# Kernel tuning notes

Measured on AMD Instinct MI355X. Metric: run time of the kernel, lower is better.

## Reference

```python
"""Hybrid bidirectional encoder trunk of DEPTH layers. Each layer:
  1. macaron half-step SwiGLU FFN (residual weight 1/2)
  2. parallel head-group token mixing on one normalised, adaLN-modulated input:
     one combined input projection whose columns are split among
       - 4 FNet Fourier heads (Re of 2-D DFT over positions x head channels, then a linear map)
       - 4 differential-attention heads (two softmax maps per head, rotary q/k, learned lambda,
         per-head RMS sub-norm scaled by (1 - lambda_init)), dense over all positions, swept in
         128-query blocks
       - 4 multi-scale centred mean-pooling groups (windows 2/4/8/16, cumulative-sum form, minus
         the token, per-group linear map, per-channel scale)
     group outputs are concatenated and passed through one output projection
  3. macaron half-step SwiGLU FFN (residual weight 1/2)
Every sub-layer uses sandwich RMSNorm (pre and post) and adaLN shift/scale/gate from c.

Inputs:  x (BATCH, SEQ, D_MODEL) f32, c (BATCH, D_MODEL) f32, positions (SEQ,) int32,
         per-layer parameters stacked on a leading DEPTH axis.
Output:  (BATCH, SEQ, D_MODEL)
"""
import math
import jax, jax.numpy as jnp
from jax import lax

D_MODEL = 1024
BATCH = 8
SEQ = 4096
DEPTH = 2

D_MIX = D_MODEL
D_FOURIER = D_MIX // 4
N_FOURIER_HEADS = 4
FOURIER_HEAD_DIM = D_FOURIER // N_FOURIER_HEADS
D_DIFF = D_MIX // 2
N_DIFF_HEADS = 4
DIFF_HEAD_DIM = D_DIFF // (2 * N_DIFF_HEADS)
DIFF_V_DIM = 2 * DIFF_HEAD_DIM
D_POOL = D_MIX - D_FOURIER - D_DIFF
POOL_WINDOWS = (2, 4, 8, 16)
N_POOL_GROUPS = len(POOL_WINDOWS)
POOL_GROUP_DIM = D_POOL // N_POOL_GROUPS
D_IN_PROJ = D_FOURIER + 3 * D_DIFF + D_POOL
D_FF = ((8 * D_MODEL // 3 + 127) // 128) * 128
N_SUBLAYERS = 3
ROPE_THETA = 10000.0
Q_BLOCK = 128
NORM_EPS = 1e-6
SUBLN_EPS = 1e-5
MACARON_WEIGHT = 0.5


def rms_norm(x, g, eps=NORM_EPS):
    xf = x.astype(jnp.float32)
    y = xf * lax.rsqrt(jnp.mean(xf * xf, axis=-1, keepdims=True) + eps)
    return (y * g.astype(jnp.float32)).astype(x.dtype)


def modulate(h, shift, scale):
    return h * (1 + scale[:, None, :]) + shift[:, None, :]


def rope_tables(positions):
    inv = 1.0 / (ROPE_THETA ** (jnp.arange(0, DIFF_HEAD_DIM, 2, dtype=jnp.float32) / DIFF_HEAD_DIM))
    ang = positions.astype(jnp.float32)[:, None] * inv[None, :]
    ang = jnp.concatenate([ang, ang], axis=-1)
    return jnp.cos(ang), jnp.sin(ang)


def apply_rope(t, cos, sin):
    t1, t2 = jnp.split(t, 2, axis=-1)
    rot = jnp.concatenate([-t2, t1], axis=-1)
    return (t * cos[None, :, None, :] + rot * sin[None, :, None, :]).astype(t.dtype)


def swiglu(h, w_gu, w_down):
    g, u = jnp.split(h @ w_gu, 2, axis=-1)
    return (jax.nn.silu(g) * u) @ w_down


def fourier_mixer(u, w_f):
    B, S, _ = u.shape
    uh = u.reshape(B, S, N_FOURIER_HEADS, FOURIER_HEAD_DIM).astype(jnp.float32)
    f = jnp.fft.fft2(uh, axes=(1, 3), norm="ortho").real
    return f.reshape(B, S, D_FOURIER).astype(u.dtype) @ w_f


def diff_attention(q, k, v, lam, lambda_init, g_subln, cos, sin):
    B, S, _ = q.shape
    H, d = N_DIFF_HEADS, DIFF_HEAD_DIM
    q = apply_rope(q.reshape(B, S, 2 * H, d), cos, sin)
    k = apply_rope(k.reshape(B, S, 2 * H, d), cos, sin)
    q = q.reshape(B, S, H, 2, d).transpose(0, 2, 3, 1, 4)
    k = k.reshape(B, S, H, 2, d).transpose(0, 2, 3, 1, 4)
    v = v.reshape(B, S, H, DIFF_V_DIM).transpose(0, 2, 1, 3)
    nblk = S // Q_BLOCK
    qb = q.reshape(B, H, 2, nblk, Q_BLOCK, d).transpose(3, 0, 1, 2, 4, 5)
    scale = d ** -0.5

    def block(q_blk):
        s = jnp.einsum('bhmqd,bhmkd->bhmqk', q_blk, k).astype(jnp.float32) * scale
        p = jax.nn.softmax(s, axis=-1)
        a = p[:, :, 0] - lam * p[:, :, 1]
        return jnp.einsum('bhqk,bhkv->bhqv', a.astype(v.dtype), v)

    o = lax.map(block, qb)
    o = o.transpose(1, 0, 3, 2, 4).reshape(B, S, H, DIFF_V_DIM)
    o = rms_norm(o, g_subln, SUBLN_EPS) * (1.0 - lambda_init)
    return o.reshape(B, S, D_DIFF)


def pool_mixer(u, w_pool, pool_scale):
    B, S, _ = u.shape
    uf = u.astype(jnp.float32)
    pos = jnp.arange(S)
    outs = []
    for g, w in enumerate(POOL_WINDOWS):
        xg = uf[..., g * POOL_GROUP_DIM:(g + 1) * POOL_GROUP_DIM]
        half = w // 2
        xp = jnp.pad(xg, ((0, 0), (half + 1, half), (0, 0)))
        cs = jnp.cumsum(xp, axis=1)
        win_sum = cs[:, w:w + S] - cs[:, 0:S]
        count = (jnp.minimum(pos + half, S) - jnp.maximum(pos - half, 0)).astype(jnp.float32)
        outs.append(win_sum / count[None, :, None] - xg)
    pooled = jnp.stack(outs, axis=2)
    y = jnp.einsum('bsgc,gcd->bsgd', pooled.astype(u.dtype), w_pool).reshape(B, S, D_POOL)
    return y * pool_scale


def setup_inputs(seed: int = 0) -> dict:
    key = jax.random.key(seed)
    ks = jax.random.split(key, 20)
    L, D = DEPTH, D_MODEL

    def dense(k, shape, fan_in):
        return jax.random.normal(k, shape, jnp.float32) * (fan_in ** -0.5)

    def noise(k, shape, s):
        return s * jax.random.normal(k, shape, jnp.float32)

    return {
        "x": jax.random.normal(ks[0], (BATCH, SEQ, D), jnp.float32),
        "c": jax.random.normal(ks[1], (BATCH, D), jnp.float32),
        "positions": jnp.arange(SEQ, dtype=jnp.int32),
        "w_ada": dense(ks[2], (L, D, N_SUBLAYERS * 3 * D), D),
        "b_ada": noise(ks[3], (L, N_SUBLAYERS * 3 * D), 0.01),
        "g_pre": 1.0 + noise(ks[4], (L, N_SUBLAYERS, D), 0.02),
        "g_post": 1.0 + noise(ks[5], (L, N_SUBLAYERS, D), 0.02),
        "w_ff_gu": dense(ks[6], (L, 2, D, 2 * D_FF), D),
        "w_ff_down": dense(ks[7], (L, 2, D_FF, D), D_FF),
        "w_in": dense(ks[8], (L, D, D_IN_PROJ), D),
        "w_fourier": dense(ks[9], (L, D_FOURIER, D_FOURIER), D_FOURIER),
        "lambda_q1": noise(ks[10], (L, DIFF_HEAD_DIM), 0.1),
        "lambda_k1": noise(ks[11], (L, DIFF_HEAD_DIM), 0.1),
        "lambda_q2": noise(ks[12], (L, DIFF_HEAD_DIM), 0.1),
        "lambda_k2": noise(ks[13], (L, DIFF_HEAD_DIM), 0.1),
        "g_subln": 1.0 + noise(ks[14], (L, DIFF_V_DIM), 0.02),
        "w_pool": dense(ks[15], (L, N_POOL_GROUPS, POOL_GROUP_DIM, POOL_GROUP_DIM), POOL_GROUP_DIM),
        "pool_scale": 1.0 + noise(ks[16], (L, D_POOL), 0.1),
        "w_out": dense(ks[17], (L, D_MIX, D), D_MIX),
    }


def reference(x, c, positions, w_ada, b_ada, g_pre, g_post, w_ff_gu, w_ff_down, w_in,
              w_fourier, lambda_q1, lambda_k1, lambda_q2, lambda_k2, g_subln, w_pool,
              pool_scale, w_out):
    B = x.shape[0]
    D = D_MODEL
    cos, sin = rope_tables(positions)
    c_act = jax.nn.silu(c)
    splits = [D_FOURIER, D_FOURIER + D_DIFF, D_FOURIER + 2 * D_DIFF, D_FOURIER + 3 * D_DIFF]
    for l in range(DEPTH):
        ada = (c_act @ w_ada[l] + b_ada[l]).reshape(B, N_SUBLAYERS, 3, D)
        shift, scale, gate = ada[:, :, 0], ada[:, :, 1], ada[:, :, 2]

        h = modulate(rms_norm(x, g_pre[l, 0]), shift[:, 0], scale[:, 0])
        y = swiglu(h, w_ff_gu[l, 0], w_ff_down[l, 0])
        x = x + MACARON_WEIGHT * gate[:, 0][:, None, :] * rms_norm(y, g_post[l, 0])

        h = modulate(rms_norm(x, g_pre[l, 1]), shift[:, 1], scale[:, 1])
        proj = h @ w_in[l]
        u_f, q, k, v, u_p = jnp.split(proj, splits, axis=-1)
        lambda_init = 0.8 - 0.6 * math.exp(-0.3 * l)
        lam = (jnp.exp(jnp.sum(lambda_q1[l].astype(jnp.float32) * lambda_k1[l].astype(jnp.float32)))
               - jnp.exp(jnp.sum(lambda_q2[l].astype(jnp.float32) * lambda_k2[l].astype(jnp.float32)))
               + lambda_init)
        y_f = fourier_mixer(u_f, w_fourier[l])
        y_d = diff_attention(q, k, v, lam, lambda_init, g_subln[l], cos, sin)
        y_p = pool_mixer(u_p, w_pool[l], pool_scale[l])
        y = jnp.concatenate([y_f, y_d, y_p], axis=-1) @ w_out[l]
        x = x + gate[:, 1][:, None, :] * rms_norm(y, g_post[l, 1])

        h = modulate(rms_norm(x, g_pre[l, 2]), shift[:, 2], scale[:, 2])
        y = swiglu(h, w_ff_gu[l, 1], w_ff_down[l, 1])
        x = x + MACARON_WEIGHT * gate[:, 2][:, None, :] * rms_norm(y, g_post[l, 2])
    return x
```

## Files before the change

### kernel.hip

```cpp
#include <hip/hip_runtime.h>
#include <hip/hip_cooperative_groups.h>
#include <cstdio>
#include <cstdint>
namespace cg = cooperative_groups;
namespace pg8 {
#define PG8_LAS __attribute__((address_space(3)))
typedef unsigned short bf16_t;
typedef short bf16x8 __attribute__((ext_vector_type(8)));
typedef float f32x4 __attribute__((ext_vector_type(4)));
typedef unsigned u32x4 __attribute__((ext_vector_type(4)));
constexpr int BM = 256, BK = 64, HALF = 128, HTB = HALF * BK * 2  , STAGE_BYTES = 8 * HTB, NXCD = 8, WGM = 8;

__host__ __device__ __forceinline__ int lds_byte(int r, int c) { const int st = (r >> 4) * 2 + (c >> 5), rr = r & 15, cc = c & 31, ob = rr * 64 + cc * 2; return st * 1024 + (ob ^ (((ob >> 9) & 1) << 5)); }
__host__ __device__ __forceinline__ void stage_rc(int b, int& R, int& C) { const int st = b / 1024, sb = b % 1024, swz = sb ^ (((sb >> 9) & 1) << 5); R = (st >> 1) * 16 + swz / 64; C = (st & 1) * 32 + (swz % 64) / 2; }
__host__ __device__ __forceinline__ int perm32(int rho) { const int n = rho >> 4, i = rho & 15; return 8 * (i >> 2) + 4 * n + (i & 3); }

struct Unit { int pm, pn; };
struct Gemm { const bf16_t* A; const bf16_t* Bt; int M, N, K; };

struct StaticOrder {
    int nM, nN, nwg, G, c;
    __host__ __device__ void init(int M, int N, int G_, int c_) { nM = M / BM; nN = N / BM; nwg = nM * nN; G = G_; c = c_; }
    __host__ __device__ bool next(int i, Unit& u) const {
        const long L = (long)i * G + c; if (L >= nwg) return false;
// ... 150 lines not shown
        PG8_WAIT_V(4); PG8_BAR;
        PG8_STAGE(PG8_SB(1, 0), cB + kstep, voffB); PG8_STAGE(PG8_SA(1, 0), cA + kstep, voffA); PG8_STAGE(PG8_SB(1, 1), cB + hstep + kstep, voffB);
        PG8_WAIT_V(6); PG8_BAR;
    }
    for (;;) {
        const bool has_next = S.next(ui + 1, nxt);
        const char* nA = has_next ? (const char*)g.A + (size_t)nxt.pm * tstep : cA; const char* nB = has_next ? (const char*)g.Bt + (size_t)nxt.pn * tstep : cB;
        for (int t = 0; t < nt; t += 2) {
            const bool last = (t == nt - 2);
            const char* a1 = cA + (size_t)(t + 1) * kstep;
            const char* a2 = last ? nA : cA + (size_t)(t + 2) * kstep; const char* b2 = last ? nB : cB + (size_t)(t + 2) * kstep;
            const char* a3 = a2 + kstep; const char* b3 = b2 + kstep;
            if (last && has_next) S.a_ready(nxt);
            if constexpr (SP2) {
            PG8_LDB(B0, 0, 0); PG8_LDB(B1, 0, 1); PG8_SCHED; PG8_LDA(At, 0, 0); PG8_STAGE(PG8_SA(1, 1), a1 + hstep, voffA);
            PG8_WAIT_V(8); PG8_WAIT_L(0); PG8_BAR; PG8_MMA(0, 0, At, B0); PG8_MMA(0, 1, At, B1); PG8_BAR; PG8_SCHED;
            PG8_LDA(At, 0, 1); PG8_STAGE(PG8_SB(0, 0), b2, voffB); PG8_STAGE(PG8_SB(0, 1), b2 + hstep, voffB); PG8_STAGE(PG8_SA(0, 0), a2, voffA);
            PG8_WAIT_V(8); PG8_WAIT_L(0); PG8_BAR; PG8_MMA(1, 0, At, B0); PG8_MMA(1, 1, At, B1); PG8_BAR; PG8_SCHED;
            PG8_LDB(B0, 1, 0); PG8_LDB(B1, 1, 1); PG8_SCHED; PG8_LDA(At, 1, 0); PG8_STAGE(PG8_SA(0, 1), a2 + hstep, voffA);
            PG8_WAIT_V(8); PG8_WAIT_L(0); PG8_BAR; PG8_MMA(0, 0, At, B0); PG8_MMA(0, 1, At, B1); PG8_BAR; PG8_SCHED;
            PG8_LDA(At, 1, 1); PG8_STAGE(PG8_SB(1, 0), b3, voffB); PG8_STAGE(PG8_SB(1, 1), b3 + hstep, voffB); PG8_STAGE(PG8_SA(1, 0), a3, voffA);
            PG8_WAIT_V(8); PG8_WAIT_L(0); PG8_BAR; PG8_MMA(1, 0, At, B0); PG8_MMA(1, 1, At, B1); PG8_BAR; PG8_SCHED;
            } else {
            PG8_LDB(B0, 0, 0); PG8_SCHED; PG8_LDA(At, 0, 0); PG8_STAGE(PG8_SA(1, 1), a1 + hstep, voffA);
            PG8_WAIT_L(8); PG8_BAR; PG8_WAIT_L(0); PG8_MMA(0, 0, At, B0); PG8_BAR; PG8_SCHED;
            PG8_LDB(B1, 0, 1); PG8_STAGE(PG8_SB(0, 0), b2, voffB);
            PG8_BAR; PG8_WAIT_L(0); PG8_MMA(0, 1, At, B1); PG8_BAR;
            PG8_LDA(At, 0, 1); PG8_STAGE(PG8_SA(0, 0), a2, voffA);
            PG8_BAR; PG8_WAIT_L(0); PG8_MMA(1, 0, At, B0); PG8_BAR; PG8_SCHED;
            PG8_STAGE(PG8_SB(0, 1), b2 + hstep, voffB);
            PG8_WAIT_V(6); PG8_BAR; PG8_MMA(1, 1, At, B1); PG8_BAR;
            PG8_LDB(B0, 1, 0); PG8_SCHED; PG8_LDA(At, 1, 0); PG8_STAGE(PG8_SA(0, 1), a2 + hstep, voffA);
            PG8_WAIT_L(8); PG8_BAR; PG8_WAIT_L(0); PG8_MMA(0, 0, At, B0); PG8_BAR; PG8_SCHED;
            PG8_LDB(B1, 1, 1); PG8_STAGE(PG8_SB(1, 0), b3, voffB);
            PG8_BAR; PG8_WAIT_L(0); PG8_MMA(0, 1, At, B1); PG8_BAR;
            PG8_LDA(At, 1, 1); PG8_STAGE(PG8_SA(1, 0), a3, voffA);
            PG8_BAR; PG8_WAIT_L(0); PG8_MMA(1, 0, At, B0); PG8_BAR; PG8_SCHED;
            PG8_STAGE(PG8_SB(1, 1), b3 + hstep, voffB);
            PG8_WAIT_V(6); PG8_BAR; PG8_MMA(1, 1, At, B1); PG8_BAR;
            }
        }
        if constexpr (ALIGN_EPI) { if (wr == 0) PG8_BAR; }
        if constexpr (!Epi::AFTER_DRAIN) { E(acc, cur, wr, wc, fr, fq); S.done(cur); }
        if (!has_next) break;
#pragma unroll
        for (int a = 0; a < 2; ++a)
#pragma unroll
            for (int b = 0; b < 2; ++b)
#pragma unroll
                for (int m = 0; m < 4; ++m)
#pragma unroll
                    for (int n = 0; n < 2; ++n) acc[a][b][m][n] = (f32x4){0.f, 0.f, 0.f, 0.f};
        cur = nxt; cA = nA; cB = nB; ++ui;
        if constexpr (ALIGN_EPI) { if (wr == 1) PG8_BAR; }
    }
    PG8_WAIT_V(0);
    if constexpr (!ALIGN_EPI) { if (wr == 0) PG8_BAR; }
    PG8_BAR;
    if constexpr (Epi::AFTER_DRAIN) { E.fused(acc, cur, wr, wc, fr, fq, lds, wid, lane); S.done(cur); }
#undef PG8_SA
#undef PG8_SB
#undef PG8_STAGE
#undef PG8_LDA
#undef PG8_LDB
#undef PG8_MMA
#undef PG8_WAIT_V
#undef PG8_WAIT_L
#undef PG8_BAR
#undef PG8_SCHED
}
}

#define LAS __attribute__((address_space(3)))
typedef unsigned short bf16_t;
typedef float f32x4 __attribute__((ext_vector_type(4)));
typedef float f32x16 __attribute__((ext_vector_type(16)));
typedef unsigned u32x4 __attribute__((ext_vector_type(4)));
typedef unsigned u32x2 __attribute__((ext_vector_type(2)));
typedef short bf16x8 __attribute__((ext_vector_type(8)));

constexpr int DM = 1024, NB = 8, SEQ = 4096, NTOK = NB * SEQ, DEPTH = 2, DFF = 2816, NGU = 2 * DFF, NIN = 2304, NQKP = 1280;
constexpr int NWAVES = 8, NTHREADS = 512;
constexpr size_t MiB = 1u << 20;
constexpr size_t WS_WGU = 0, WS_WD = 44 * MiB, WS_WIN = 66 * MiB, WS_WOUT = 75 * MiB, WS_DFT = 80 * MiB, WS_ADA = 144 * MiB, WS_ROPE = 145 * MiB, WS_SCAL = 146 * MiB,
                 WS_HY = 148 * MiB, WS_BIG = 212 * MiB, WS_QKP = WS_BIG, WS_VT = 292 * MiB, WS_FT = 324 * MiB, WS_MIX = 356 * MiB, WS_END = 420 * MiB;
constexpr int LDS_BYTES = 147456;

using pg8::cvt_pk_bf16;
__device__ __forceinline__ float bf2f(unsigned short b) { return __uint_as_float((unsigned)b << 16); }
__device__ __forceinline__ float wave_sum(float v) {
#pragma unroll
    for (int o = 1; o < 64; o <<= 1) v += __shfl_xor(v, o);
    return v;
}
#define LDS_WAIT() asm volatile("s_waitcnt lgkmcnt(0)" ::: "memory")

struct Args {
    const float* x; const float* c; const int* pos; const float* w_ada; const float* b_ada; const float* g_pre; const float* g_post;
    const float* w_gu; const float* w_down; const float* w_in; const float* w_f; const float* lq1; const float* lk1; const float* lq2; const float* lk2;
    const float* g_subln; const float* w_pool; const float* pool_scale; const float* w_out;
    float* out; unsigned char* ws; int ph_lo, ph_hi;
};

__device__ __forceinline__ void tr_item(const float* W, int ldw, int k0, int n0, bf16_t* WT, int ldt, int dbase, int dmul, float scale, LAS float* scr, int lane) {
#pragma unroll 8
    for (int i = 0; i < 32; ++i) { const int kk = 2 * i + (lane >> 5); scr[kk * 33 + (lane & 31)] = W[(size_t)(k0 + kk) * ldw + n0 + (lane & 31)]; }
    LDS_WAIT(); asm volatile("" ::: "memory");
    const int c = lane & 7;
#pragma unroll
    for (int j = 0; j < 4; ++j) { const int n = (lane >> 3) + 8 * j; const LAS float* s = scr + (8 * c) * 33 + n;
        u32x4 o; o.x = cvt_pk_bf16(s[0 * 33] * scale, s[1 * 33] * scale); o.y = cvt_pk_bf16(s[2 * 33] * scale, s[3 * 33] * scale);
        o.z = cvt_pk_bf16(s[4 * 33] * scale, s[5 * 33] * scale); o.w = cvt_pk_bf16(s[6 * 33] * scale, s[7 * 33] * scale);
        *(u32x4*)(WT + (size_t)(dbase + n * dmul) * ldt + k0 + 8 * c) = o; }
    LDS_WAIT(); asm volatile("" ::: "memory");
}

__device__ __forceinline__ void fold_apply(const float* Wsrc, int ncon, const LAS float* M, bf16_t* dst, int tid) {
#pragma unroll 1
    for (int i = 0; i < 2; ++i) { const int k = tid + 512 * i; float acc[16];
#pragma unroll
        for (int j = 0; j < 16; ++j) acc[j] = 0.f;
        const float* wr = Wsrc + (size_t)k * 2048;
#pragma unroll 1
        for (int hc = 0; hc < ncon; hc += 4) { const f32x4 w4 = *(const f32x4*)(wr + hc);
#pragma unroll
            for (int e = 0; e < 4; ++e) { const LAS f32x4* mp = (const LAS f32x4*)(M + (hc + e) * 16);
#pragma unroll
                for (int q = 0; q < 4; ++q) { const f32x4 mv = mp[q]; acc[4 * q] += w4[e] * mv[0]; acc[4 * q + 1] += w4[e] * mv[1]; acc[4 * q + 2] += w4[e] * mv[2]; acc[4 * q + 3] += w4[e] * mv[3]; } } }
#pragma unroll
        for (int j = 0; j < 16; ++j) dst[(size_t)j * 1024 + k] = (bf16_t)(cvt_pk_bf16(acc[j], 0.f) & 0xffffu); }
}

__device__ __forceinline__ void prologue(const Args& a, LAS unsigned char* lds, int G, int bid) {
    const int tid = threadIdx.x, lane = tid & 63, wave = __builtin_amdgcn_readfirstlane(tid >> 6);
    unsigned char* ws = a.ws;
    bf16_t* WGU = (bf16_t*)(ws + WS_WGU); bf16_t* WD = (bf16_t*)(ws + WS_WD); bf16_t* WIN = (bf16_t*)(ws + WS_WIN); bf16_t* WOUT = (bf16_t*)(ws + WS_WOUT);
    for (int it = bid; it < 384; it += G) {
        LAS float* Mf = (LAS float*)lds;
        if (it < 64) {
            const int l = it >> 5, part = (it >> 4) & 1, j0 = (it & 15) * 16;
            const float* wf = a.w_f + (size_t)l * 256 * 256;
#pragma unroll 1
            for (int i = 0; i < 8; ++i) { const int e = tid + 512 * i, hc = e >> 4, jj = e & 15, h = hc >> 6, cc = hc & 63; float s = 0.f;
#pragma unroll 4
                for (int cp = 0; cp < 64; ++cp) { const float rev = (float)((cc * cp) & 63) * (1.0f / 64.0f);
                    const float t = part ? __builtin_amdgcn_sinf(rev) : __builtin_amdgcn_cosf(rev);
                    s += t * wf[(size_t)(h * 64 + cp) * 256 + j0 + jj]; }
                Mf[hc * 16 + jj] = s * (1.0f / 512.0f); }
            __syncthreads();
            fold_apply(a.w_in + (size_t)l * 1024 * 2048, 256, Mf, WIN + ((size_t)l * NIN + 1280 + part * 256 + j0) * 1024, tid);
            __syncthreads();
        } else if (it < 96) {
            const int r = it - 64, l = r >> 4, g = (r >> 2) & 3, d0 = (r & 3) * 16;
            for (int e = tid; e < 1024; e += 512) { const int cc = e >> 4, dd = e & 15;
                Mf[e] = a.w_pool[(((size_t)l * 4 + g) * 64 + cc) * 64 + d0 + dd] * a.pool_scale[l * 256 + g * 64 + d0 + dd]; }
            __syncthreads();
            fold_apply(a.w_in + (size_t)l * 1024 * 2048 + 1792 + g * 64, 64, Mf, WIN + ((size_t)l * NIN + 1024 + g * 64 + d0) * 1024, tid);
            __syncthreads();
        } else {
            const int r = it - 96, l = r / 144, j0 = (r % 144) * 64;
            LAS float* cact = (LAS float*)lds;
            LAS float* red = (LAS float*)(lds + 32768);
            for (int e = tid; e < 8192; e += 512) { const float v = a.c[e]; cact[e] = v / (1.0f + __expf(-v)); }
            __syncthreads();
            const int col = tid & 63, kg = tid >> 6; float acc[8];
#pragma unroll
            for (int b = 0; b < 8; ++b) acc[b] = 0.f;
// ... 53 lines not shown
            const double rv = (double)ang * 0.15915494309189535; const double fr = rv - __builtin_rint(rv); const float f = (float)fr;
            rope[e * 2] = __builtin_amdgcn_cosf(f); rope[e * 2 + 1] = __builtin_amdgcn_sinf(f); }
        if (gt < 2) { const int l = (int)gt; float s1 = 0.f, s2 = 0.f;
            for (int i = 0; i < 64; ++i) { s1 += a.lq1[l * 64 + i] * a.lk1[l * 64 + i]; s2 += a.lq2[l * 64 + i] * a.lk2[l * 64 + i]; }
            const float li = 0.8f - 0.6f * __expf(-0.3f * (float)l);
            float* sc = (float*)(ws + WS_SCAL); sc[2 * l] = __expf(s1) - __expf(s2) + li; sc[2 * l + 1] = 1.0f - li; }
    }
}

template <bool HAS_Y, bool HAS_NORM>
__device__ __forceinline__ void thin_phase(const Args& a, const float* xsrc, int lpost, int sub_post, float wres, int lpre, int sub_pre, int G, int bid) {
    int tid_ = threadIdx.x; asm volatile("" : "+v"(tid_));
    const int tid = tid_, lane = tid & 63, wave = tid >> 6;
    const float* ada = (const float*)(a.ws + WS_ADA); bf16_t* HY = (bf16_t*)(a.ws + WS_HY);
    for (int rb = bid * NWAVES + wave; rb < NTOK / 16; rb += G * NWAVES) {
        const int row0 = rb * 16, b = row0 >> 12;
        f32x4 cg_[4], gs[4], sh[4];
#pragma unroll
        for (int j = 0; j < 4; ++j) { const int col = 4 * (lane + 64 * j);
            if (HAS_Y) { const f32x4 gate = *(const f32x4*)(ada + ((size_t)(lpost * 8 + b) * 9 + sub_post * 3 + 2) * 1024 + col);
                const f32x4 gp = *(const f32x4*)(a.g_post + (size_t)(lpost * 3 + sub_post) * 1024 + col); cg_[j] = gate * gp * wres; }
            if (HAS_NORM) { const f32x4 gpre = *(const f32x4*)(a.g_pre + (size_t)(lpre * 3 + sub_pre) * 1024 + col);
                const f32x4 scl = *(const f32x4*)(ada + ((size_t)(lpre * 8 + b) * 9 + sub_pre * 3 + 1) * 1024 + col);
                sh[j] = *(const f32x4*)(ada + ((size_t)(lpre * 8 + b) * 9 + sub_pre * 3 + 0) * 1024 + col); gs[j] = gpre * (scl + 1.0f); } }
#pragma unroll 2
        for (int rr = 0; rr < 16; ++rr) { const size_t ro = (size_t)(row0 + rr) * 1024;
            f32x4 x[4];
#pragma unroll
            for (int j = 0; j < 4; ++j) x[j] = *(const f32x4*)(xsrc + ro + 4 * (lane + 64 * j));
            if (HAS_Y) { f32x4 y[4]; float ss = 0.f;
#pragma unroll
                for (int j = 0; j < 4; ++j) { const u32x2 yw = *(const u32x2*)(HY + ro + 4 * (lane + 64 * j));
                    y[j][0] = __uint_as_float(yw.x << 16); y[j][1] = __uint_as_float(yw.x & 0xffff0000u); y[j][2] = __uint_as_float(yw.y << 16); y[j][3] = __uint_as_float(yw.y & 0xffff0000u);
                    ss += (y[j][0] * y[j][0] + y[j][1] * y[j][1]) + (y[j][2] * y[j][2] + y[j][3] * y[j][3]); }
                const float rstd = 1.0f / sqrtf(wave_sum(ss) * (1.0f / 1024.0f) + 1e-6f);
#pragma unroll
                for (int j = 0; j < 4; ++j) { x[j] = x[j] + cg_[j] * y[j] * rstd; *(f32x4*)(a.out + ro + 4 * (lane + 64 * j)) = x[j]; } }
            if (HAS_NORM) { float ss = 0.f;
#pragma unroll
                for (int j = 0; j < 4; ++j) ss += (x[j][0] * x[j][0] + x[j][1] * x[j][1]) + (x[j][2] * x[j][2] + x[j][3] * x[j][3]);
                const float rstd = 1.0f / sqrtf(wave_sum(ss) * (1.0f / 1024.0f) + 1e-6f);
#pragma unroll
                for (int j = 0; j < 4; ++j) { const f32x4 hv = x[j] * rstd * gs[j] + sh[j]; u32x2 w; w.x = cvt_pk_bf16(hv[0], hv[1]); w.y = cvt_pk_bf16(hv[2], hv[3]);
                    *(u32x2*)(HY + ro + 4 * (lane + 64 * j)) = w; } }
        }
    }
}

namespace att {
constexpr int ROWB = 144, KBY = 64 * ROWB, STAGE = 2 * KBY + 128 * ROWB;
#define MFMA32(a_, b_, c_) __builtin_amdgcn_mfma_f32_32x32x16_bf16((a_), (b_), (c_), 0, 0, 0)
__device__ __forceinline__ float swapmax(float m) { auto rr = __builtin_amdgcn_permlane32_swap(__float_as_uint(m), __float_as_uint(m), false, false); return __builtin_fmaxf(__uint_as_float(rr[0]), __uint_as_float(rr[1])); }
__device__ __forceinline__ float swapsum(float m) { auto rr = __builtin_amdgcn_permlane32_swap(__float_as_uint(m), __float_as_uint(m), false, false); return __uint_as_float(rr[0]) + __uint_as_float(rr[1]); }
__device__ __forceinline__ bf16x8 pack8(const f32x16& p, int s) { u32x4 w; w.x = cvt_pk_bf16(p[8 * s], p[8 * s + 1]); w.y = cvt_pk_bf16(p[8 * s + 2], p[8 * s + 3]); w.z = cvt_pk_bf16(p[8 * s + 4], p[8 * s + 5]); w.w = cvt_pk_bf16(p[8 * s + 6], p[8 * s + 7]); return __builtin_bit_cast(bf16x8, w); }

__device__ __forceinline__ void attn_unit(LAS unsigned char* lds, const bf16_t* QKP, const bf16_t* VT, bf16_t* MIX, int b, int h, int qb, float lam, float oml, const float* gsub) {
    int tid_ = threadIdx.x; asm volatile("" : "+v"(tid_));
    const int tid = tid_, lane = tid & 63, wid = __builtin_amdgcn_readfirstlane(tid >> 6), r32 = lane & 31, hi = lane >> 5, map = wid >> 2, rg = wid & 3;
    const size_t tok0 = (size_t)b * SEQ;
    const int lkey = tid >> 3, lch = tid & 7;
    const bf16_t* kg0 = QKP + (tok0 + lkey) * NQKP + 512 + (2 * h) * 64 + lch * 8;
    const bf16_t* vg0 = VT + (size_t)(h * 128 + lkey) * NTOK + tok0 + lch * 8;
    const int lk_off = lkey * ROWB + lch * 16, lv_off = 2 * KBY + lkey * ROWB + lch * 16;
    u32x4 kr0, kr1, vr0, vr1;
#define ATT_LOAD(t) do { kr0 = *(const u32x4*)(kg0 + (size_t)(t) * 64 * NQKP); kr1 = *(const u32x4*)(kg0 + (size_t)(t) * 64 * NQKP + 64); \
                         vr0 = *(const u32x4*)(vg0 + (t) * 64); vr1 = *(const u32x4*)(vg0 + (size_t)64 * NTOK + (t) * 64); } while (0)
#define ATT_STORE(st) do { LAS unsigned char* sb_ = lds + (st) * STAGE; *(LAS u32x4*)(sb_ + lk_off) = kr0; *(LAS u32x4*)(sb_ + KBY + lk_off) = kr1; \
                           *(LAS u32x4*)(sb_ + lv_off) = vr0; *(LAS u32x4*)(sb_ + lv_off + 64 * ROWB) = vr1; } while (0)
    ATT_LOAD(0);
    const bf16_t* qg = QKP + (tok0 + qb * 128 + rg * 32 + r32) * NQKP + (2 * h + map) * 64 + hi * 8;
    bf16x8 qr[4];
#pragma unroll
    for (int d0 = 0; d0 < 4; ++d0) qr[d0] = *(const bf16x8*)(qg + d0 * 16);
    const int m16 = r32 & 15, g4 = m16 >> 2, g4p = (g4 == 1) ? 2 : (g4 == 2) ? 1 : g4, prow = (r32 & 16) | (g4p << 2) | (r32 & 3);
    const int kfa = map * KBY + prow * ROWB + hi * 16, vfa = 2 * KBY + r32 * ROWB + hi * 16;
    f32x16 o[4];
#pragma unroll
    for (int v = 0; v < 4; ++v)
#pragma unroll
        for (int r = 0; r < 16; ++r) o[v][r] = 0.f;
    float mhat = 0.f, lsum = 0.f;
    ATT_STORE(0);
    __syncthreads();
#pragma unroll 1
    for (int t = 0; t < 64; ++t) {
        const int st = t & 1;
        if (t + 1 < 64) ATT_LOAD(t + 1);
        const LAS unsigned char* sb = lds + st * STAGE;
        f32x16 p0, p1;
#pragma unroll
        for (int r = 0; r < 16; ++r) { p0[r] = -mhat; p1[r] = -mhat; }
#pragma unroll
        for (int d0 = 0; d0 < 4; ++d0) { const bf16x8 k0 = *(const LAS bf16x8*)(sb + kfa + d0 * 32), k1 = *(const LAS bf16x8*)(sb + kfa + 32 * ROWB + d0 * 32);
            p0 = MFMA32(k0, qr[d0], p0); p1 = MFMA32(k1, qr[d0], p1); }
        float rm = __builtin_fmaxf(p0[0], p1[0]);
#pragma unroll
        for (int r = 1; r < 16; ++r) rm = __builtin_fmaxf(rm, __builtin_fmaxf(p0[r], p1[r]));
        rm = swapmax(rm);
        const bool first = (t == 0);
        if (first || __any(rm > 8.0f)) {
            const float dl = first ? rm : __builtin_fmaxf(rm, 0.f); mhat += dl;
#pragma unroll
            for (int r = 0; r < 16; ++r) { p0[r] -= dl; p1[r] -= dl; }
            if (!first) { const float al = __builtin_amdgcn_exp2f(-dl); lsum *= al;
#pragma unroll
                for (int v = 0; v < 4; ++v)
#pragma unroll
                    for (int r = 0; r < 16; ++r) o[v][r] *= al; }
        }
        float sacc = 0.f;
#pragma unroll
        for (int r = 0; r < 16; ++r) { p0[r] = __builtin_amdgcn_exp2f(p0[r]); p1[r] = __builtin_amdgcn_exp2f(p1[r]); sacc += p0[r] + p1[r]; }
        lsum += sacc;
        bf16x8 pf[4]; pf[0] = pack8(p0, 0); pf[1] = pack8(p0, 1); pf[2] = pack8(p1, 0); pf[3] = pack8(p1, 1);
#pragma unroll
        for (int v = 0; v < 4; ++v)
#pragma unroll
            for (int ks = 0; ks < 4; ++ks) { const bf16x8 vf = *(const LAS bf16x8*)(sb + vfa + v * 32 * ROWB + ks * 32); o[v] = MFMA32(vf, pf[ks], o[v]); }
        if (t + 1 < 64) ATT_STORE(st ^ 1);
        __syncthreads();
    }
#undef ATT_LOAD
#undef ATT_STORE
    const float inv = 1.0f / swapsum(lsum);
#pragma unroll
    for (int v = 0; v < 4; ++v)
#pragma unroll
        for (int r = 0; r < 16; ++r) o[v][r] *= inv;
    LAS float* cmb = (LAS float*)lds;
    if (map == 1) {
#pragma unroll
        for (int v = 0; v < 4; ++v)
#pragma unroll
            for (int r = 0; r < 16; ++r) cmb[(rg * 64 + v * 16 + r) * 64 + lane] = o[v][r];
    }
    __syncthreads();
    if (map == 0) {
        float ss = 0.f;
#pragma unroll
        for (int v = 0; v < 4; ++v)
#pragma unroll
            for (int r = 0; r < 16; ++r) { const float d = o[v][r] - lam * cmb[(rg * 64 + v * 16 + r) * 64 + lane]; o[v][r] = d; ss += d * d; }
        ss = swapsum(ss);
        const float rstd = oml / sqrtf(ss * (1.0f / 128.0f) + 1e-5f);
        bf16_t* op = MIX + (tok0 + qb * 128 + rg * 32 + r32) * 1024 + 256 + h * 128;
#pragma unroll
        for (int v = 0; v < 4; ++v)
#pragma unroll
            for (int q = 0; q < 4; ++q) { const int vc = 32 * v + 8 * q + 4 * hi; const f32x4 g = *(const f32x4*)(gsub + vc);
                u32x2 w; w.x = cvt_pk_bf16(o[v][4 * q] * rstd * g[0], o[v][4 * q + 1] * rstd * g[1]); w.y = cvt_pk_bf16(o[v][4 * q + 2] * rstd * g[2], o[v][4 * q + 3] * rstd * g[3]);
                *(u32x2*)(op + vc) = w; }
    }
    __syncthreads();
}
}

__device__ __forceinline__ void pool_item(const bf16_t* QKP, bf16_t* MIX, int item) {
    const int tid = threadIdx.x, c = tid & 255, half = tid >> 8, b = item >> 6, s0 = (item & 63) * 64 + half * 32;
    const int hf = 1 << (c >> 6);
    const bf16_t* zp = QKP + ((size_t)b * SEQ) * NQKP + 1024 + c;
    for (int s = s0; s < s0 + 32; ++s) { const int lo = s - hf < 0 ? 0 : s - hf, hi = s + hf > SEQ ? SEQ : s + hf; float sum = 0.f;
        for (int j = lo; j < hi; ++j) sum += bf2f(zp[(size_t)j * NQKP]);
        const float v = sum / (float)(hi - lo) - bf2f(zp[(size_t)s * NQKP]);
        MIX[((size_t)b * SEQ + s) * 1024 + 768 + c] = (bf16_t)(cvt_pk_bf16(v, 0.f) & 0xffffu); }
}

#ifndef NO_ATT
#define ATTN_CALL(u) att::attn_unit(lds, QKP, VT, MIX, (u) >> 7, ((u) >> 5) & 3, (u) & 31, lam, oml, gsub)
#else
#define ATTN_CALL(u) (void)0
#endif
#ifdef NO_GEMM
#define GEMM_PHASE(...) (void)0
#else
#define GEMM_PHASE(...) pg8::gemm_phase<__VA_ARGS__>
#endif
typedef const __attribute__((address_space(4))) Args* CArgsP;
#if defined(__HIP_DEVICE_COMPILE__)
__device__ __forceinline__ Args load_args() { CArgsP p = (CArgsP)__builtin_amdgcn_kernarg_segment_ptr(); asm volatile("" : "+s"(p)); return *p; }
#else
__device__ __forceinline__ Args load_args() { return Args{}; }
#endif
__global__ void __launch_bounds__(NTHREADS, 2) fwd_kernel(Args a_in) {
    extern __shared__ __attribute__((aligned(16))) unsigned char lds_raw[];
    LAS unsigned char* lds = (LAS unsigned char*)lds_raw;
    const int G0 = gridDim.x, bid0 = blockIdx.x;
    const int lo = a_in.ph_lo, hi = a_in.ph_hi;
    int ph = 0; int l0 = 0, f0 = 0;
#define PHASE_BEGIN if (ph >= lo && ph < hi) { const Args a = load_args(); unsigned char* ws = a.ws; int G = G0, bid = bid0, l = l0, f = f0; asm volatile("" : "+s"(G), "+s"(bid), "+s"(l), "+s"(f)); \
    const int vcu = (G % 8 == 0) ? (bid % 8) * (G / 8) + bid / 8 : bid; (void)vcu; (void)l; (void)f; \
    bf16_t* WGU = (bf16_t*)(ws + WS_WGU); bf16_t* WD = (bf16_t*)(ws + WS_WD); bf16_t* WIN = (bf16_t*)(ws + WS_WIN); bf16_t* WOUT = (bf16_t*)(ws + WS_WOUT); \
    bf16_t* DFT = (bf16_t*)(ws + WS_DFT); bf16_t* HY = (bf16_t*)(ws + WS_HY); bf16_t* HID = (bf16_t*)(ws + WS_BIG); \
    bf16_t* QKP = (bf16_t*)(ws + WS_QKP); bf16_t* VT = (bf16_t*)(ws + WS_VT); bf16_t* FT = (bf16_t*)(ws + WS_FT); bf16_t* MIX = (bf16_t*)(ws + WS_MIX); \
    const float* rope = (const float*)(ws + WS_ROPE); const float* scal = (const float*)(ws + WS_SCAL); \
    (void)WGU; (void)WD; (void)WIN; (void)WOUT; (void)DFT; (void)HY; (void)HID; (void)QKP; (void)VT; (void)FT; (void)MIX; (void)rope; (void)scal;
#define PHASE_END   if (ph + 1 < hi) cg::this_grid().sync(); } ++ph;

#ifndef NO_PRO
    PHASE_BEGIN prologue(a, lds, G, bid); PHASE_END
#endif
    PHASE_BEGIN thin_phase<false, true>(a, a.x, 0, 0, 0.f, 0, 0, G, bid); PHASE_END
#pragma unroll 1
    for (l0 = 0; l0 < DEPTH; ++l0) {
#pragma unroll 1
        for (f0 = 0; f0 < 2; ++f0) {
            if (f0 == 1) {
                PHASE_BEGIN
                { pg8::Gemm g{HY, WIN + (size_t)l * NIN * 1024, NTOK, NQKP, 1024}; pg8::StaticOrder S; S.init(NTOK, NQKP, G, bid); pg8::EpiRope E{QKP, rope};
                  GEMM_PHASE(pg8::EpiRope, pg8::StaticOrder, true, true)(lds, g, S, E); }
                { pg8::Gemm g{WIN + ((size_t)l * NIN + 1280) * 1024, HY, 1024, NTOK, 1024}; pg8::StaticOrder S; S.init(1024, NTOK, G, bid); pg8::EpiChanMajor E{FT, VT};
                  GEMM_PHASE(pg8::EpiChanMajor, pg8::StaticOrder, true, true)(lds, g, S, E); }
                PHASE_END
                PHASE_BEGIN
                for (int it = vcu; it < 512; it += G) pool_item(QKP, MIX, it);
                __syncthreads();
                const int xc = vcu >> 5, jl = vcu & 31;
                { pg8::Gemm g{DFT, FT, SEQ, NB * 256, 2 * SEQ}; pg8::DftOrder S; S.G = G; S.c = (G == 256) ? (jl < 16 ? xc * 16 + jl : 128) : bid;
                  pg8::EpiBf16 E{MIX, 1024, 256, (size_t)SEQ * 1024};
                  GEMM_PHASE(pg8::EpiBf16, pg8::DftOrder, true, true)(lds, g, S, E); }
                __syncthreads();
                { const float lam = scal[2 * l], oml = scal[2 * l + 1]; const float* gsub = a.g_subln + l * 128;
                  if (G == 256) { const int u0 = jl < 16 ? 3 * jl : 48 + 5 * (jl - 16), nu = jl < 16 ? 3 : 5;
                      for (int i = 0; i < nu; ++i) { const int u = xc * 128 + u0 + i; ATTN_CALL(u); } }
                  else for (int u = bid; u < 1024; u += G) ATTN_CALL(u); }
                PHASE_END
                PHASE_BEGIN
                { pg8::Gemm g{MIX, WOUT + (size_t)l * 1024 * 1024, NTOK, 1024, 1024}; pg8::StaticOrder S; S.init(NTOK, 1024, G, bid); pg8::EpiBf16 E{HY, 1024, 0, 0};
                  GEMM_PHASE(pg8::EpiBf16, pg8::StaticOrder, true, true)(lds, g, S, E); }
                PHASE_END
                PHASE_BEGIN thin_phase<true, true>(a, a.out, l, 1, 1.0f, l, 2, G, bid); PHASE_END
            }
            PHASE_BEGIN
            { pg8::Gemm g{HY, WGU + (size_t)(l * 2 + f) * NGU * 1024, NTOK, NGU, 1024}; pg8::StaticOrder S; S.init(NTOK, NGU, G, bid); pg8::EpiSwiglu E{HID, DFF};
              GEMM_PHASE(pg8::EpiSwiglu, pg8::StaticOrder, true, true)(lds, g, S, E); }
            PHASE_END
            PHASE_BEGIN
            { pg8::Gemm g{HID, WD + (size_t)(l * 2 + f) * 1024 * DFF, NTOK, 1024, DFF}; pg8::StaticOrder S; S.init(NTOK, 1024, G, bid); pg8::EpiBf16 E{HY, 1024, 0, 0};
              GEMM_PHASE(pg8::EpiBf16, pg8::StaticOrder, true, true)(lds, g, S, E); }
            PHASE_END
            if (f0 == 0) { PHASE_BEGIN thin_phase<true, true>(a, (l == 0) ? a.x : a.out, l, 0, 0.5f, l, 1, G, bid); PHASE_END }
            else if (l0 + 1 < DEPTH) { PHASE_BEGIN thin_phase<true, true>(a, a.out, l, 2, 0.5f, l + 1, 0, G, bid); PHASE_END }
            else { PHASE_BEGIN thin_phase<true, false>(a, a.out, l, 2, 0.5f, 0, 0, G, bid); PHASE_END }
        }
    }
#undef PHASE_BEGIN
#undef PHASE_END
}

constexpr int N_PHASES = 2 + DEPTH * 10;

extern "C" void kernel_launch(void* const* d_in, const int* in_sizes, int n_in, void* d_out, int out_size, void* d_ws, size_t ws_size, hipStream_t stream) {
    static int grid = 0;
    if (grid == 0) {
        if (n_in != 19 || ws_size < WS_END) { fprintf(stderr, "kernel_launch: unexpected inputs (n_in %d, ws %zu)\n", n_in, ws_size); grid = -1; return; }
        int dev = 0, cus = 0, per_cu = 0;
        hipGetDevice(&dev); hipDeviceGetAttribute(&cus, hipDeviceAttributeMultiprocessorCount, dev);
        if (hipFuncSetAttribute((const void*)fwd_kernel, hipFuncAttributeMaxDynamicSharedMemorySize, LDS_BYTES) != hipSuccess) { fprintf(stderr, "kernel_launch: hipFuncSetAttribute failed\n"); grid = -1; return; }
        if (hipOccupancyMaxActiveBlocksPerMultiprocessor(&per_cu, (const void*)fwd_kernel, NTHREADS, LDS_BYTES) != hipSuccess || per_cu < 1) { fprintf(stderr, "kernel_launch: occupancy query says %d\n", per_cu); per_cu = 1; }
        (void)hipGetLastError();
        grid = cus * 1;
        fprintf(stderr, "kernel_launch: grid %d (cus %d, per_cu %d)\n", grid, cus, per_cu);
    }
    if (grid < 0) return;
    Args a{};
    a.x = (const float*)d_in[0]; a.c = (const float*)d_in[1]; a.pos = (const int*)d_in[2]; a.w_ada = (const float*)d_in[3]; a.b_ada = (const float*)d_in[4];
    a.g_pre = (const float*)d_in[5]; a.g_post = (const float*)d_in[6]; a.w_gu = (const float*)d_in[7]; a.w_down = (const float*)d_in[8]; a.w_in = (const float*)d_in[9];
    a.w_f = (const float*)d_in[10]; a.lq1 = (const float*)d_in[11]; a.lk1 = (const float*)d_in[12]; a.lq2 = (const float*)d_in[13]; a.lk2 = (const float*)d_in[14];
    a.g_subln = (const float*)d_in[15]; a.w_pool = (const float*)d_in[16]; a.pool_scale = (const float*)d_in[17]; a.w_out = (const float*)d_in[18];
    a.out = (float*)d_out; a.ws = (unsigned char*)d_ws; a.ph_lo = 0; a.ph_hi = N_PHASES;
    void* args[] = {&a};
    hipError_t e = hipLaunchCooperativeKernel((const void*)fwd_kernel, dim3(grid), dim3(NTHREADS), args, LDS_BYTES, stream);
    if (e != hipSuccess) fprintf(stderr, "kernel_launch: cooperative launch failed: %s (grid %d)\n", hipGetErrorString(e), grid);
}
```

Before: 5.124 ms.

## Add hierarchical XCD grid barrier, vectorized sliding-window pooling, and scheduled attention LDS loads

Replaces the cooperative-groups grid sync after the first phase with a custom two-level barrier. Blocks first count within their XCD through atomic counters, then one leader per XCD syncs globally, which is meant to cut grid-wide sync cost. The pooling mixer is rewritten from a per-element scalar loop into a vectorized sliding-window sum, with each thread handling 8 tokens × 8 channels. The attention inner loop hoists K/V LDS reads and separates them from the MFMAs with sched_barriers so loads overlap compute. The barrier adds risk through spin timeouts and memory-ordering subtleties, and probe macros are added but stay disabled.

```diff
diff --git a/kernel.hip b/kernel.hip
--- a/kernel.hip
+++ b/kernel.hip
@@ -256,7 +256,7 @@
 constexpr int DM = 1024, NB = 8, SEQ = 4096, NTOK = NB * SEQ, DEPTH = 2, DFF = 2816, NGU = 2 * DFF, NIN = 2304, NQKP = 1280;
 constexpr int NWAVES = 8, NTHREADS = 512;
 constexpr size_t MiB = 1u << 20;
-constexpr size_t WS_WGU = 0, WS_WD = 44 * MiB, WS_WIN = 66 * MiB, WS_WOUT = 75 * MiB, WS_DFT = 80 * MiB, WS_ADA = 144 * MiB, WS_ROPE = 145 * MiB, WS_SCAL = 146 * MiB,
+constexpr size_t WS_WGU = 0, WS_WD = 44 * MiB, WS_WIN = 66 * MiB, WS_WOUT = 75 * MiB, WS_DFT = 80 * MiB, WS_ADA = 144 * MiB, WS_ROPE = 145 * MiB, WS_SCAL = 146 * MiB, WS_BARW = 147 * MiB,
                  WS_HY = 148 * MiB, WS_BIG = 212 * MiB, WS_QKP = WS_BIG, WS_VT = 292 * MiB, WS_FT = 324 * MiB, WS_MIX = 356 * MiB, WS_END = 420 * MiB;
 constexpr int LDS_BYTES = 147456;
 
@@ -476,17 +476,28 @@
     float mhat = 0.f, lsum = 0.f;
     ATT_STORE(0);
     __syncthreads();
+#define ATT_SB() __builtin_amdgcn_sched_barrier(0)
 #pragma unroll 1
     for (int t = 0; t < 64; ++t) {
         const int st = t & 1;
-        if (t + 1 < 64) ATT_LOAD(t + 1);
+        { const int tn = (t + 1 < 64) ? t + 1 : 63; ATT_LOAD(tn); }
         const LAS unsigned char* sb = lds + st * STAGE;
+        bf16x8 kf[8];
+#pragma unroll
+        for (int d0 = 0; d0 < 4; ++d0) { kf[2 * d0] = *(const LAS bf16x8*)(sb + kfa + d0 * 32); kf[2 * d0 + 1] = *(const LAS bf16x8*)(sb + kfa + 32 * ROWB + d0 * 32); }
+        ATT_SB();
         f32x16 p0, p1;
 #pragma unroll
         for (int r = 0; r < 16; ++r) { p0[r] = -mhat; p1[r] = -mhat; }
 #pragma unroll
-        for (int d0 = 0; d0 < 4; ++d0) { const bf16x8 k0 = *(const LAS bf16x8*)(sb + kfa + d0 * 32), k1 = *(const LAS bf16x8*)(sb + kfa + 32 * ROWB + d0 * 32);
-            p0 = MFMA32(k0, qr[d0], p0); p1 = MFMA32(k1, qr[d0], p1); }
+        for (int d0 = 0; d0 < 4; ++d0) { p0 = MFMA32(kf[2 * d0], qr[d0], p0); p1 = MFMA32(kf[2 * d0 + 1], qr[d0], p1); }
+        ATT_SB();
+        bf16x8 va[8];
+#pragma unroll
+        for (int v = 0; v < 2; ++v)
+#pragma unroll
+            for (int ks = 0; ks < 4; ++ks) va[v * 4 + ks] = *(const LAS bf16x8*)(sb + vfa + v * 32 * ROWB + ks * 32);
+        ATT_SB();
         float rm = __builtin_fmaxf(p0[0], p1[0]);
 #pragma unroll
         for (int r = 1; r < 16; ++r) rm = __builtin_fmaxf(rm, __builtin_fmaxf(p0[r], p1[r]));
@@ -507,13 +518,22 @@
         for (int r = 0; r < 16; ++r) { p0[r] = __builtin_amdgcn_exp2f(p0[r]); p1[r] = __builtin_amdgcn_exp2f(p1[r]); sacc += p0[r] + p1[r]; }
         lsum += sacc;
         bf16x8 pf[4]; pf[0] = pack8(p0, 0); pf[1] = pack8(p0, 1); pf[2] = pack8(p1, 0); pf[3] = pack8(p1, 1);
-#pragma unroll
-        for (int v = 0; v < 4; ++v)
-#pragma unroll
-            for (int ks = 0; ks < 4; ++ks) { const bf16x8 vf = *(const LAS bf16x8*)(sb + vfa + v * 32 * ROWB + ks * 32); o[v] = MFMA32(vf, pf[ks], o[v]); }
+        ATT_SB();
+#pragma unroll
+        for (int v = 0; v < 2; ++v)
+#pragma unroll
+            for (int ks = 0; ks < 4; ++ks) kf[v * 4 + ks] = *(const LAS bf16x8*)(sb + vfa + (v + 2) * 32 * ROWB + ks * 32);
+        ATT_SB();
+#pragma unroll
+        for (int ks = 0; ks < 4; ++ks) { o[0] = MFMA32(va[ks], pf[ks], o[0]); o[1] = MFMA32(va[4 + ks], pf[ks], o[1]); }
+        ATT_SB();
+#pragma unroll
+        for (int ks = 0; ks < 4; ++ks) { o[2] = MFMA32(kf[ks], pf[ks], o[2]); o[3] = MFMA32(kf[4 + ks], pf[ks], o[3]); }
+        ATT_SB();
         if (t + 1 < 64) ATT_STORE(st ^ 1);
         __syncthreads();
     }
+#undef ATT_SB
 #undef ATT_LOAD
 #undef ATT_STORE
     const float inv = 1.0f / swapsum(lsum);
@@ -549,14 +569,33 @@
 }
 }
 
-__device__ __forceinline__ void pool_item(const bf16_t* QKP, bf16_t* MIX, int item) {
-    const int tid = threadIdx.x, c = tid & 255, half = tid >> 8, b = item >> 6, s0 = (item & 63) * 64 + half * 32;
-    const int hf = 1 << (c >> 6);
-    const bf16_t* zp = QKP + ((size_t)b * SEQ) * NQKP + 1024 + c;
-    for (int s = s0; s < s0 + 32; ++s) { const int lo = s - hf < 0 ? 0 : s - hf, hi = s + hf > SEQ ? SEQ : s + hf; float sum = 0.f;
-        for (int j = lo; j < hi; ++j) sum += bf2f(zp[(size_t)j * NQKP]);
-        const float v = sum / (float)(hi - lo) - bf2f(zp[(size_t)s * NQKP]);
-        MIX[((size_t)b * SEQ + s) * 1024 + 768 + c] = (bf16_t)(cvt_pk_bf16(v, 0.f) & 0xffffu); }
+template <int HF> __device__ __forceinline__ void pool_body(const bf16_t* zp, bf16_t* op, int s0) {
+    u32x4 zz[8 + 2 * HF];
+#pragma unroll
+    for (int i = 0; i < 8 + 2 * HF; ++i) { const int s = s0 - HF + i; zz[i] = (s >= 0 && s < SEQ) ? *(const u32x4*)(zp + (ptrdiff_t)(s - s0) * NQKP) : (u32x4){0u, 0u, 0u, 0u}; }
+    float w[8];
+#pragma unroll
+    for (int e = 0; e < 8; ++e) w[e] = 0.f;
+#define POOL_Z(i, e) (((e) & 1) ? __uint_as_float(zz[i][(e) >> 1] & 0xffff0000u) : __uint_as_float(zz[i][(e) >> 1] << 16))
+#pragma unroll
+    for (int i = 0; i < 2 * HF; ++i)
+#pragma unroll
+        for (int e = 0; e < 8; ++e) w[e] += POOL_Z(i, e);
+#pragma unroll
+    for (int tk = 0; tk < 8; ++tk) { const int s = s0 + tk; const int lo = s - HF < 0 ? 0 : s - HF, hi = s + HF > SEQ ? SEQ : s + HF; const float ic = 1.0f / (float)(hi - lo);
+        float o[8];
+#pragma unroll
+        for (int e = 0; e < 8; ++e) { o[e] = w[e] * ic - POOL_Z(HF + tk, e); w[e] += POOL_Z(2 * HF + tk, e) - POOL_Z(tk, e); }
+        u32x4 ov; ov.x = cvt_pk_bf16(o[0], o[1]); ov.y = cvt_pk_bf16(o[2], o[3]); ov.z = cvt_pk_bf16(o[4], o[5]); ov.w = cvt_pk_bf16(o[6], o[7]);
+        *(u32x4*)(op + (size_t)tk * 1024) = ov; }
+#undef POOL_Z
+}
+__device__ __forceinline__ void pool_block(const bf16_t* QKP, bf16_t* MIX, int item) {
+    const int tid = threadIdx.x, lane = tid & 63, wave = __builtin_amdgcn_readfirstlane(tid >> 6), g = wave & 3, sub = lane & 7;
+    const int tg = (item * 2 + (wave >> 2)) * 8 + (lane >> 3), b = tg >> 9, s0 = (tg & 511) * 8;
+    const bf16_t* zp = QKP + ((size_t)b * SEQ + s0) * NQKP + 1024 + g * 64 + sub * 8;
+    bf16_t* op = MIX + ((size_t)b * SEQ + s0) * 1024 + 768 + g * 64 + sub * 8;
+    if (g == 0) pool_body<1>(zp, op, s0); else if (g == 1) pool_body<2>(zp, op, s0); else if (g == 2) pool_body<4>(zp, op, s0); else pool_body<8>(zp, op, s0);
 }
 
 #ifndef NO_ATT
@@ -569,6 +608,75 @@
 #else
 #define GEMM_PHASE(...) pg8::gemm_phase<__VA_ARGS__>
 #endif
+typedef unsigned v4u __attribute__((ext_vector_type(4)));
+#define XB_TMO      128
+#define XB_XCNT(j)  (256  + 64 * (j))
+#define XB_XSUB(j)  (1280 + 64 * (j))
+#define XB_XGEN(j)  (2304 + 64 * (j))
+#define XB_TOP      3328
+#define XB_TOPGEN   3392
+#define XCD_BAR_WORDS 3456
+#define XB_SPIN_CAP (1u << 18)
+
+__device__ __forceinline__ unsigned xb_ld(unsigned* p)              { return __hip_atomic_load(p, __ATOMIC_RELAXED, __HIP_MEMORY_SCOPE_AGENT); }
+__device__ __forceinline__ unsigned xb_add(unsigned* p, unsigned v) { return __hip_atomic_fetch_add(p, v, __ATOMIC_RELAXED, __HIP_MEMORY_SCOPE_AGENT); }
+__device__ __forceinline__ unsigned xb_xcc_id() { return (unsigned)__builtin_amdgcn_s_getreg((3 << 11) | 20) & 0xFu; }
+#define XB_SPIN(cond, bar) do { unsigned _sp = 0; while (cond) { __builtin_amdgcn_s_sleep(1); \
+    if ((++_sp & 255u) == 0u) { if (xb_ld(&(bar)[XB_TMO])) break; if (_sp > XB_SPIN_CAP) { atomicAdd(&(bar)[XB_TMO], 1u); break; } } } } while (0)
+
+struct XcdBarrier {
+    unsigned* bar; unsigned x;
+    volatile LAS unsigned* st;
+};
+
+__device__ __forceinline__ XcdBarrier xcd_barrier_post(unsigned* bar, volatile LAS unsigned* st) {
+    XcdBarrier b; b.bar = bar; b.x = xb_xcc_id(); b.st = st;
+    if (threadIdx.x == 0) (void)xb_add(&bar[XB_XCNT(b.x)], 1u);
+    return b;
+}
+__device__ __forceinline__ void xcd_barrier_complete(unsigned* bar, unsigned x, unsigned& nloc, unsigned& nx) {
+    const unsigned G = gridDim.x * gridDim.y * gridDim.z;
+    unsigned sum, cnt, mine, sp = 0u;
+    for (;;) {
+        sum = 0u; cnt = 0u; mine = 0u;
+#pragma unroll
+        for (unsigned j = 0; j < 16; ++j) { const unsigned c = xb_ld(&bar[XB_XCNT(j)]); sum += c; cnt += (c > 0u) ? 1u : 0u; mine = (j == x) ? c : mine; }
+        if (sum == G) break;
+        __builtin_amdgcn_s_sleep(1);
+        if ((++sp & 255u) == 0u) { if (xb_ld(&bar[XB_TMO])) break; if (sp > XB_SPIN_CAP) { atomicAdd(&bar[XB_TMO], 1u); break; } }
+    }
+    nloc = mine > 0u ? mine : 1u; nx = cnt > 0u ? cnt : 1u;
+}
+
+__device__ __forceinline__ void xcd_barrier(const XcdBarrier& b) {
+    asm volatile("s_waitcnt vmcnt(0)" ::: "memory");
+    __syncthreads();
+    if (threadIdx.x == 0) {
+        unsigned* bar = b.bar;
+        __builtin_amdgcn_s_waitcnt(0);
+        unsigned nloc = b.st[0], nx = b.st[1];
+        if (nloc == 0u) { xcd_barrier_complete(bar, b.x, nloc, nx); b.st[0] = nloc; b.st[1] = nx; }
+        const unsigned old = xb_add(&bar[XB_XSUB(b.x)], 1u);
+        const unsigned gen = old / nloc;
+        if (old + 1u == (gen + 1u) * nloc) {
+            __builtin_amdgcn_fence(__ATOMIC_RELEASE, "agent");
+            asm volatile("s_waitcnt vmcnt(0)" ::: "memory");
+            const unsigned og = xb_add(&bar[XB_TOP], 1u);
+            const unsigned tg = og / nx;
+            if (og + 1u == (tg + 1u) * nx) xb_add(&bar[XB_TOPGEN], 1u);
+            else XB_SPIN(xb_ld(&bar[XB_TOPGEN]) == tg, bar);
+            __builtin_amdgcn_fence(__ATOMIC_ACQUIRE, "agent");
+            xb_add(&bar[XB_XGEN(b.x)], 1u);
+            asm volatile("s_waitcnt vmcnt(0)" ::: "memory");
+        } else {
+            XB_SPIN(xb_ld(&bar[XB_XGEN(b.x)]) == gen, bar);
+            __builtin_amdgcn_fence(__ATOMIC_ACQUIRE, "agent");
+            asm volatile("s_waitcnt vmcnt(0)" ::: "memory");
+        }
+    }
+    __syncthreads();
+}
+
 typedef const __attribute__((address_space(4))) Args* CArgsP;
 #if defined(__HIP_DEVICE_COMPILE__)
 __device__ __forceinline__ Args load_args() { CArgsP p = (CArgsP)__builtin_amdgcn_kernarg_segment_ptr(); asm volatile("" : "+s"(p)); return *p; }
@@ -580,6 +688,11 @@
     LAS unsigned char* lds = (LAS unsigned char*)lds_raw;
     const int G0 = gridDim.x, bid0 = blockIdx.x;
     const int lo = a_in.ph_lo, hi = a_in.ph_hi;
+    volatile LAS unsigned* xst = (volatile LAS unsigned*)(lds + 131072 + 64);
+    if (threadIdx.x < 2) xst[threadIdx.x] = 0u;
+    if (bid0 == 0) { unsigned* bw = (unsigned*)(a_in.ws + WS_BARW); for (int i = threadIdx.x; i < XCD_BAR_WORDS; i += NTHREADS) bw[i] = 0u; }
+    __syncthreads();
+    XcdBarrier xbar; xbar.bar = nullptr; xbar.x = 0; xbar.st = nullptr; bool bar_up = false;
     int ph = 0; int l0 = 0, f0 = 0;
 #define PHASE_BEGIN if (ph >= lo && ph < hi) { const Args a = load_args(); unsigned char* ws = a.ws; int G = G0, bid = bid0, l = l0, f = f0; asm volatile("" : "+s"(G), "+s"(bid), "+s"(l), "+s"(f)); \
     const int vcu = (G % 8 == 0) ? (bid % 8) * (G / 8) + bid / 8 : bid; (void)vcu; (void)l; (void)f; \
@@ -588,12 +701,15 @@
     bf16_t* QKP = (bf16_t*)(ws + WS_QKP); bf16_t* VT = (bf16_t*)(ws + WS_VT); bf16_t* FT = (bf16_t*)(ws + WS_FT); bf16_t* MIX = (bf16_t*)(ws + WS_MIX); \
     const float* rope = (const float*)(ws + WS_ROPE); const float* scal = (const float*)(ws + WS_SCAL); \
     (void)WGU; (void)WD; (void)WIN; (void)WOUT; (void)DFT; (void)HY; (void)HID; (void)QKP; (void)VT; (void)FT; (void)MIX; (void)rope; (void)scal;
-#define PHASE_END   if (ph + 1 < hi) cg::this_grid().sync(); } ++ph;
+#define PHASE_END   if (ph + 1 < hi) { if (!bar_up) { cg::this_grid().sync(); xbar = xcd_barrier_post((unsigned*)(a.ws + WS_BARW), xst); bar_up = true; } else xcd_barrier(xbar); } } ++ph;
 
 #ifndef NO_PRO
     PHASE_BEGIN prologue(a, lds, G, bid); PHASE_END
 #endif
     PHASE_BEGIN thin_phase<false, true>(a, a.x, 0, 0, 0.f, 0, 0, G, bid); PHASE_END
+#ifdef PROBE_SYNC
+    for (int i_ = 0; i_ < 20; ++i_) xcd_barrier(xbar);
+#endif
 #pragma unroll 1
     for (l0 = 0; l0 < DEPTH; ++l0) {
 #pragma unroll 1
@@ -606,17 +722,31 @@
                   GEMM_PHASE(pg8::EpiChanMajor, pg8::StaticOrder, true, true)(lds, g, S, E); }
                 PHASE_END
                 PHASE_BEGIN
-                for (int it = vcu; it < 512; it += G) pool_item(QKP, MIX, it);
+#ifdef PROBE_MIX
+                for (int rep_ = 0; rep_ < 2; ++rep_) {
+#endif
+                for (int it = vcu; it < 256; it += G) pool_block(QKP, MIX, it);
                 __syncthreads();
                 const int xc = vcu >> 5, jl = vcu & 31;
                 { pg8::Gemm g{DFT, FT, SEQ, NB * 256, 2 * SEQ}; pg8::DftOrder S; S.G = G; S.c = (G == 256) ? (jl < 16 ? xc * 16 + jl : 128) : bid;
                   pg8::EpiBf16 E{MIX, 1024, 256, (size_t)SEQ * 1024};
-                  GEMM_PHASE(pg8::EpiBf16, pg8::DftOrder, true, true)(lds, g, S, E); }
+                  GEMM_PHASE(pg8::EpiBf16, pg8::DftOrder, true, true)(lds, g, S, E);
+#ifdef PROBE_DFT
+                  __syncthreads(); GEMM_PHASE(pg8::EpiBf16, pg8::DftOrder, true, true)(lds, g, S, E);
+#endif
+                }
                 __syncthreads();
                 { const float lam = scal[2 * l], oml = scal[2 * l + 1]; const float* gsub = a.g_subln + l * 128;
                   if (G == 256) { const int u0 = jl < 16 ? 3 * jl : 48 + 5 * (jl - 16), nu = jl < 16 ? 3 : 5;
-                      for (int i = 0; i < nu; ++i) { const int u = xc * 128 + u0 + i; ATTN_CALL(u); } }
+                      for (int i = 0; i < nu; ++i) { const int u = xc * 128 + u0 + i; ATTN_CALL(u);
+#ifdef PROBE_ATT
+                          ATTN_CALL(u);
+#endif
+                      } }
                   else for (int u = bid; u < 1024; u += G) ATTN_CALL(u); }
+#ifdef PROBE_MIX
+                __syncthreads(); }
+#endif
                 PHASE_END
                 PHASE_BEGIN
                 { pg8::Gemm g{MIX, WOUT + (size_t)l * 1024 * 1024, NTOK, 1024, 1024}; pg8::StaticOrder S; S.init(NTOK, 1024, G, bid); pg8::EpiBf16 E{HY, 1024, 0, 0};
@@ -626,7 +756,11 @@
             }
             PHASE_BEGIN
             { pg8::Gemm g{HY, WGU + (size_t)(l * 2 + f) * NGU * 1024, NTOK, NGU, 1024}; pg8::StaticOrder S; S.init(NTOK, NGU, G, bid); pg8::EpiSwiglu E{HID, DFF};
-              GEMM_PHASE(pg8::EpiSwiglu, pg8::StaticOrder, true, true)(lds, g, S, E); }
+              GEMM_PHASE(pg8::EpiSwiglu, pg8::StaticOrder, true, true)(lds, g, S, E);
+#ifdef PROBE_GU
+              __syncthreads(); GEMM_PHASE(pg8::EpiSwiglu, pg8::StaticOrder, true, true)(lds, g, S, E);
+#endif
+            }
             PHASE_END
             PHASE_BEGIN
             { pg8::Gemm g{HID, WD + (size_t)(l * 2 + f) * 1024 * DFF, NTOK, 1024, DFF}; pg8::StaticOrder S; S.init(NTOK, 1024, G, bid); pg8::EpiBf16 E{HY, 1024, 0, 0};
```

Result: faster. 4.436 ms (-13.4%).
